# Performance work log

Hardware: AMD Instinct MI355X
Metric: run time of the kernel (lower is better)

Reference implementation:

```python
"""One layer of a hybrid decoder trunk with parallel head groups (Hymba-style).

Per layer (pre-RMSNorm everywhere, plain residual adds):
  x = x + 0.5 * SwiGLU_1(RMSNorm(x))                       # macaron half-step FFN (before mixing)
  h = RMSNorm(x)
  [attn_q|attn_k|attn_v|m_q|m_k|m_v|m_o|m_i|m_f] = h @ W_in  # ONE combined input projection
  y_A = differential attention (4 heads, NoPE, causal, 128-query blocks)
  y_B = mLSTM matrix memory (4 heads, causal conv on q/k, exp input gate,
        sigmoid forget gate, max stabiliser, chunkwise-parallel scan)
  x = x + concat(y_A, y_B) @ W_out                         # ONE output projection
  x = x + 0.5 * SwiGLU_2(RMSNorm(x))                       # macaron half-step FFN (after mixing)
out = RMSNorm_final(x)

Inputs: x (BATCH, SEQ, D_MODEL) float32 plus per-layer parameters stacked on a
leading DEPTH axis. Output: (BATCH, SEQ, D_MODEL).
"""
import math
import jax, jax.numpy as jnp
from jax import lax
import numpy as np

D_MODEL = 2048
BATCH = 1
SEQ = 16384
DEPTH = 1

D_MIX = D_MODEL
A_HEADS = 4
A_HEAD_DIM = 128
A_VDIM = 2 * A_HEAD_DIM
A_WIDTH = A_HEADS * A_VDIM
Q_BLOCK = 128
M_HEADS = 4
M_QK_DIM = 128
M_VDIM = 256
M_WIDTH = M_HEADS * M_VDIM
M_CHUNK = 128
CONV_K = 4
GATE_CAP = 15.0
D_FF = 256 * ((8 * D_MODEL // 3 + 255) // 256)
EPS = 1e-6

SPLIT_SIZES = [
    A_HEADS * 2 * A_HEAD_DIM,
    A_HEADS * 2 * A_HEAD_DIM,
    A_WIDTH,
    M_HEADS * M_QK_DIM,
    M_HEADS * M_QK_DIM,
    M_WIDTH,
    M_WIDTH,
    M_HEADS,
    M_HEADS,
]
N_IN = sum(SPLIT_SIZES)


def rmsnorm(x, g):
    x32 = x.astype(jnp.float32)
    y = x32 * lax.rsqrt(jnp.mean(x32 * x32, axis=-1, keepdims=True) + EPS)
    return (y * g.astype(jnp.float32)).astype(x.dtype)


def swiglu(h, w_gate, w_up, w_down):
    return (jax.nn.silu(h @ w_gate) * (h @ w_up)) @ w_down


def diff_attention(q, k, v, lam, head_gain, lam_init):
    B, S = q.shape[0], q.shape[1]
    nb = S // Q_BLOCK
    q = q * (A_HEAD_DIM ** -0.5)
    qb = q.reshape(B, nb, Q_BLOCK, A_HEADS, 2, A_HEAD_DIM).transpose(1, 0, 2, 3, 4, 5)
    kpos = jnp.arange(S)

    def block(args):
        qi, i = args
        s = jnp.einsum('bqhcd,bkhcd->bhcqk', qi, k).astype(jnp.float32)
        qpos = i * Q_BLOCK + jnp.arange(Q_BLOCK)
        mask = kpos[None, :] <= qpos[:, None]
        a = jax.nn.softmax(jnp.where(mask, s, -jnp.inf), axis=-1)
        w = a[:, :, 0] - lam * a[:, :, 1]
        return jnp.einsum('bhqk,bkhe->bqhe', w.astype(v.dtype), v)

    o = lax.map(block, (qb, jnp.arange(nb)))
    o = o.transpose(1, 0, 2, 3, 4).reshape(B, S, A_HEADS, A_VDIM)
    o = rmsnorm(o, head_gain) * (1.0 - lam_init)
    return o.reshape(B, S, A_WIDTH)


def causal_dwconv(x, w, b):
    y = lax.conv_general_dilated(
        x, w.astype(x.dtype), window_strides=(1,), padding=[(CONV_K - 1, 0)],
        dimension_numbers=('NWC', 'WIO', 'NWC'), feature_group_count=x.shape[-1])
    return y + b.astype(x.dtype)


def mlstm_chunkwise(q, k, v, i_pre, f_pre):
    B, S = q.shape[0], q.shape[1]
    nc = S // M_CHUNK
    L = M_CHUNK
    q = q.astype(jnp.float32) * (M_QK_DIM ** -0.5)
    k = k.astype(jnp.float32)
    v = v.astype(jnp.float32)

    def to_chunks(t):
        return t.reshape(B, nc, L, M_HEADS, t.shape[-1]).transpose(1, 0, 3, 2, 4)

    def gate_chunks(t):
        return t.reshape(B, nc, L, M_HEADS).transpose(1, 0, 3, 2)

    log_f = jax.nn.log_sigmoid(f_pre)
    xs = (to_chunks(q), to_chunks(k), to_chunks(v), gate_chunks(i_pre), gate_chunks(log_f))
    tri = jnp.tril(jnp.ones((L, L), dtype=bool))

    def step(carry, inp):
        C, n, m = carry
        qc, kc, vc, ig, lf = inp
        b = jnp.cumsum(lf, axis=-1)
        d_log = b[..., :, None] - b[..., None, :] + ig[..., None, :]
        d_log = jnp.where(tri, d_log, -jnp.inf)
        inter = b + m[..., None]
        m_t = jnp.maximum(inter, jnp.max(d_log, axis=-1))
        s_w = jnp.einsum('bhtd,bhsd->bhts', qc, kc) * jnp.exp(d_log - m_t[..., None])
        g = jnp.exp(inter - m_t)
        num = g[..., None] * jnp.einsum('bhtd,bhde->bhte', qc, C) + jnp.einsum('bhts,bhse->bhte', s_w, vc)
        den = g * jnp.einsum('bhtd,bhd->bht', qc, n) + jnp.sum(s_w, axis=-1)
        den = jnp.maximum(jnp.abs(den), jnp.exp(-m_t))
        h = num / den[..., None]
        b_last = b[..., -1]
        w_log = b_last[..., None] - b + ig
        m_new = jnp.maximum(b_last + m, jnp.max(w_log, axis=-1))
        ws = jnp.exp(w_log - m_new[..., None])
        g_state = jnp.exp(b_last + m - m_new)
        C_new = g_state[..., None, None] * C + jnp.einsum('bhs,bhsd,bhse->bhde', ws, kc, vc)
        n_new = g_state[..., None] * n + jnp.einsum('bhs,bhsd->bhd', ws, kc)
        return (C_new, n_new, m_new), h

    init = (jnp.zeros((B, M_HEADS, M_QK_DIM, M_VDIM), jnp.float32),
            jnp.zeros((B, M_HEADS, M_QK_DIM), jnp.float32),
            jnp.zeros((B, M_HEADS), jnp.float32))
    _, h = lax.scan(step, init, xs)
    return h.transpose(1, 0, 3, 2, 4).reshape(B, S, M_HEADS, M_VDIM)


def setup_inputs(seed: int = 0) -> dict:
    key = jax.random.key(seed)
    ks = jax.random.split(key, 24)
    f32 = jnp.float32

    def nrm(k, shape, scale):
        return jax.random.normal(k, shape, f32) * scale

    def gain(k, shape):
        return 1.0 + 0.02 * jax.random.normal(k, shape, f32)

    f_bias = jnp.linspace(3.0, 6.0, M_HEADS, dtype=f32)[None, :] + nrm(ks[13], (DEPTH, M_HEADS), 0.1)
    return {
        'x': nrm(ks[0], (BATCH, SEQ, D_MODEL), 1.0),
        'ffn1_norm': gain(ks[1], (DEPTH, D_MODEL)),
        'ffn1_w_gate': nrm(ks[2], (DEPTH, D_MODEL, D_FF), D_MODEL ** -0.5),
        'ffn1_w_up': nrm(ks[3], (DEPTH, D_MODEL, D_FF), D_MODEL ** -0.5),
        'ffn1_w_down': nrm(ks[4], (DEPTH, D_FF, D_MODEL), D_FF ** -0.5),
        'mix_norm': gain(ks[5], (DEPTH, D_MODEL)),
        'w_in': nrm(ks[6], (DEPTH, D_MODEL, N_IN), D_MODEL ** -0.5),
        'lam_q1': nrm(ks[7], (DEPTH, A_HEAD_DIM), 0.1),
        'lam_k1': nrm(ks[8], (DEPTH, A_HEAD_DIM), 0.1),
        'lam_q2': nrm(ks[9], (DEPTH, A_HEAD_DIM), 0.1),
        'lam_k2': nrm(ks[10], (DEPTH, A_HEAD_DIM), 0.1),
        'attn_head_norm': gain(ks[11], (DEPTH, A_HEADS, A_VDIM)),
        'conv_w': nrm(ks[12], (DEPTH, CONV_K, 1, 2 * M_HEADS * M_QK_DIM), CONV_K ** -0.5),
        'conv_b': nrm(ks[14], (DEPTH, 2 * M_HEADS * M_QK_DIM), 0.01),
        'b_igate': nrm(ks[15], (DEPTH, M_HEADS), 0.1),
        'b_fgate': f_bias,
        'mlstm_head_norm': gain(ks[16], (DEPTH, M_HEADS, M_VDIM)),
        'w_out': nrm(ks[17], (DEPTH, D_MIX, D_MODEL), D_MIX ** -0.5),
        'ffn2_norm': gain(ks[18], (DEPTH, D_MODEL)),
        'ffn2_w_gate': nrm(ks[19], (DEPTH, D_MODEL, D_FF), D_MODEL ** -0.5),
        'ffn2_w_up': nrm(ks[20], (DEPTH, D_MODEL, D_FF), D_MODEL ** -0.5),
        'ffn2_w_down': nrm(ks[21], (DEPTH, D_FF, D_MODEL), D_FF ** -0.5),
        'final_norm': gain(ks[22], (D_MODEL,)),
    }


def reference(x, ffn1_norm, ffn1_w_gate, ffn1_w_up, ffn1_w_down, mix_norm, w_in,
              lam_q1, lam_k1, lam_q2, lam_k2, attn_head_norm, conv_w, conv_b,
              b_igate, b_fgate, mlstm_head_norm, w_out, ffn2_norm, ffn2_w_gate,
              ffn2_w_up, ffn2_w_down, final_norm):
    B, S, _ = x.shape
    split_idx = list(np.cumsum(SPLIT_SIZES)[:-1])
    for l in range(DEPTH):
        x = x + 0.5 * swiglu(rmsnorm(x, ffn1_norm[l]), ffn1_w_gate[l], ffn1_w_up[l], ffn1_w_down[l])

        h = rmsnorm(x, mix_norm[l])
        a_q, a_k, a_v, m_q, m_k, m_v, m_o, m_i, m_f = jnp.split(h @ w_in[l], split_idx, axis=-1)

        lam_init = 0.8 - 0.6 * math.exp(-0.3 * l)
        lam = (jnp.exp(jnp.sum(lam_q1[l].astype(jnp.float32) * lam_k1[l].astype(jnp.float32)))
               - jnp.exp(jnp.sum(lam_q2[l].astype(jnp.float32) * lam_k2[l].astype(jnp.float32)))
               + lam_init)
        y_a = diff_attention(
            a_q.reshape(B, S, A_HEADS, 2, A_HEAD_DIM),
            a_k.reshape(B, S, A_HEADS, 2, A_HEAD_DIM),
            a_v.reshape(B, S, A_HEADS, A_VDIM),
            lam, attn_head_norm[l], lam_init)

        qk = jax.nn.silu(causal_dwconv(jnp.concatenate([m_q, m_k], axis=-1), conv_w[l], conv_b[l]))
        mq, mk = jnp.split(qk, 2, axis=-1)
        i_pre = m_i.astype(jnp.float32) + b_igate[l].astype(jnp.float32)
        f_pre = m_f.astype(jnp.float32) + b_fgate[l].astype(jnp.float32)
        i_pre = GATE_CAP * jnp.tanh(i_pre / GATE_CAP)
        f_pre = GATE_CAP * jnp.tanh(f_pre / GATE_CAP)
        hm = mlstm_chunkwise(
            mq.reshape(B, S, M_HEADS, M_QK_DIM),
            mk.reshape(B, S, M_HEADS, M_QK_DIM),
            m_v.reshape(B, S, M_HEADS, M_VDIM),
            i_pre, f_pre)
        hm = rmsnorm(hm, mlstm_head_norm[l]).reshape(B, S, M_WIDTH).astype(x.dtype)
        y_b = hm * jax.nn.sigmoid(m_o)

        x = x + jnp.concatenate([y_a, y_b], axis=-1) @ w_out[l]

        x = x + 0.5 * swiglu(rmsnorm(x, ffn2_norm[l]), ffn2_w_gate[l], ffn2_w_up[l], ffn2_w_down[l])
    return rmsnorm(x, final_norm)
```

## Files before the change

### kernel.hip

```cpp
#include <hip/hip_runtime.h>
#include <hip/hip_bf16.h>
#include <hip/hip_cooperative_groups.h>
#include <cstdio>
#include <cstdint>
namespace cg = cooperative_groups;

#ifndef MK_SPLIT
#define MK_SPLIT 0
#endif

namespace pg8 {
#define PG8_LAS __attribute__((address_space(3)))
typedef unsigned short bf16_t;
typedef short bf16x8 __attribute__((ext_vector_type(8)));
typedef float f32x4 __attribute__((ext_vector_type(4)));
typedef unsigned u32x4 __attribute__((ext_vector_type(4)));
constexpr int BM = 256, BK = 64, HALF = 128, HTB = HALF * BK * 2  , STAGE_BYTES = 8 * HTB, NXCD = 8, WGM = 8;

__host__ __device__ __forceinline__ int lds_byte(int r, int c) { const int st = (r >> 4) * 2 + (c >> 5), rr = r & 15, cc = c & 31, ob = rr * 64 + cc * 2; return st * 1024 + (ob ^ (((ob >> 9) & 1) << 5)); }
__host__ __device__ __forceinline__ void stage_rc(int b, int& R, int& C) { const int st = b / 1024, sb = b % 1024, swz = sb ^ (((sb >> 9) & 1) << 5); R = (st >> 1) * 16 + swz / 64; C = (st & 1) * 32 + (swz % 64) / 2; }
__host__ __device__ __forceinline__ int perm32(int rho) { const int n = rho >> 4, i = rho & 15; return 8 * (i >> 2) + 4 * n + (i & 3); }

struct Unit { int pm, pn; };
struct Gemm { const bf16_t* A; const bf16_t* Bt; int M, N, K; };
// ... 653 lines not shown
    for (int d0 = 0; d0 < 8; ++d0) qr[d0] = load8<bf16>(c.Q + (size_t)(rg * 32 + r32) * 128 + d0 * 16 + hi * 8);
    float m_reg = -1e30f, l_reg = 0.f; f32x16 o[4] = {};
    bf16x8 sk0, sk1, sa0, sa1, sb0, sb1;
    constexpr float C2 = 1.4426950408889634f * SCALE;
#define A4_G(base, kb, rows) (*(const bf16x8*)((const char*)((base) + (size_t)((kb) + (rows)) * 128) + so))
#define A4_LOAD(kb) do { sk0 = A4_G(c.K, kb, 0); sk1 = A4_G(c.K, kb, 32); sa0 = A4_G(c.V0, kb, 0); sa1 = A4_G(c.V0, kb, 32); sb0 = A4_G(c.V1, kb, 0); sb1 = A4_G(c.V1, kb, 32); } while (0)
#define A4_WRITE(buf) do { *(bf16x8*)(K_lds + (buf) * SHM_K + kws) = sk0; *(bf16x8*)(K_lds + (buf) * SHM_K + kws + 32 * 256) = sk1; \
        *(bf16x8*)(V_lds + (buf) * 2 * SHM_V + vst0) = sa0; *(bf16x8*)(V_lds + (buf) * 2 * SHM_V + vst1) = sa1; \
        *(bf16x8*)(V_lds + (buf) * 2 * SHM_V + SHM_V + vst0) = sb0; *(bf16x8*)(V_lds + (buf) * 2 * SHM_V + SHM_V + vst1) = sb1; } while (0)
#define A4_VMW() asm volatile("s_waitcnt vmcnt(0)" ::: "memory")
#define A4_PK(P, B_, OUT) do { unsigned a0_ = cvtpk(P[B_+0], P[B_+1]), a1_ = cvtpk(P[B_+2], P[B_+3]), b0_ = cvtpk(P[B_+4], P[B_+5]), b1_ = cvtpk(P[B_+6], P[B_+7]); \
        auto r0_ = __builtin_amdgcn_permlane32_swap(a0_, b0_, false, false); auto r1_ = __builtin_amdgcn_permlane32_swap(a1_, b1_, false, false); \
        u32x4 w_ = {r0_[0], r1_[0], r0_[1], r1_[1]}; OUT = *reinterpret_cast<bf16x8*>(&w_); } while (0)
#define A5_QK(T, KB) do { p = f32x16{}; \
        { const char* kb_[4]; \
          _Pragma("unroll") for (int dd = 0; dd < 4; ++dd) kb_[dd] = K_lds + (KB) * SHM_K + vh * (32 * 256) + KSWZ(r32, (dd * 16 + hi * 8) * 2); \
          _Pragma("unroll") for (int d0 = 0; d0 < 8; ++d0) { const bf16x8 b_ = *reinterpret_cast<const bf16x8*>(kb_[d0 & 3] + (d0 >> 2) * 128); p = __builtin_amdgcn_mfma_f32_32x32x16_bf16(b_, qr[d0], p, 0, 0, 0); } } } while (0)
#define A5_MAX(T) do { \
        if (64 * (T) + 32 * vh + 31 > qlo) { const int dq_ = qm - 64 * (T) - 32 * vh; \
            _Pragma("unroll") for (int r = 0; r < 16; ++r) { const int cc_ = (r & 3) + 8 * (r >> 2); if ((unsigned)(dq_ - cc_) >= 16384u) p[r] = -__builtin_inff(); } } \
        pmax_ = p[0]; \
        _Pragma("unroll") for (int r = 1; r < 16; ++r) pmax_ = fmaxf(pmax_, p[r]); \
        { auto rr_ = __builtin_amdgcn_permlane32_swap(__float_as_uint(pmax_), __float_as_uint(pmax_), false, false); pmax_ = fmaxf(__uint_as_float(rr_[0]), __uint_as_float(rr_[1])); } \
        if (hi == 0) XM[vh * 32 + r32] = pmax_; } while (0)
#define A5_SOFTMAX() do { \
        pmax_ = fmaxf(pmax_, XM[(vh ^ 1) * 32 + r32]); \
        float mn_; \
        if (__builtin_expect(__all((pmax_ - m_reg) * SCALE <= THR), 1)) { mn_ = m_reg; alpha_ = 1.f; } \
        else { mn_ = fmaxf(m_reg, pmax_); alpha_ = __builtin_amdgcn_exp2f((m_reg - mn_) * C2); m_reg = mn_; } \
        { const float mnL_ = -mn_ * C2; float ps_ = 0.f; \
          _Pragma("unroll") for (int r = 0; r < 16; ++r) { p[r] = __builtin_amdgcn_exp2f(fmaf(p[r], C2, mnL_)); ps_ += p[r]; } \
          auto rr_ = __builtin_amdgcn_permlane32_swap(__float_as_uint(ps_), __float_as_uint(ps_), false, false); ps_ = __uint_as_float(rr_[0]) + __uint_as_float(rr_[1]); \
          l_reg = l_reg * alpha_ + ps_; } \
        A4_PK(p, 0, pm0_); A4_PK(p, 8, pm1_); \
        *(bf16x8*)(X + vh * 2048 + lane * 16) = pm0_; *(bf16x8*)(X + vh * 2048 + 1024 + lane * 16) = pm1_; \
        if (hi == 0) AL[r32] = alpha_; } while (0)
    f32x16 p; float pmax_, alpha_ = 1.f; bf16x8 pm0_, pm1_;
    A4_LOAD(0); A4_VMW(); A4_WRITE(0); A4_LOAD(64); A4_VMW(); A4_WRITE(1); if (2 < NT) A4_LOAD(128);
    __syncthreads();
    A5_QK(0, 0); A5_MAX(0);
    __syncthreads();
    A5_SOFTMAX();
    __syncthreads();
#define A5_STEP(t, B) do { \
        bf16x8 pa0, pa1, pa2, pa3; \
        { const bf16x8 po0_ = *(const bf16x8*)(X + (vh ^ 1) * 2048 + lane * 16), po1_ = *(const bf16x8*)(X + (vh ^ 1) * 2048 + 1024 + lane * 16); \
          if (vh == 0) { pa0 = pm0_; pa1 = pm1_; pa2 = po0_; pa3 = po1_; } else { pa0 = po0_; pa1 = po1_; pa2 = pm0_; pa3 = pm1_; } } \
        const bool more1_ = (t) + 1 < NT; \
        if (more1_) A5_QK((t) + 1, (B) ^ 1); \
        if (__any(alpha_ < 1.f)) { \
            _Pragma("unroll") for (int d_ = 0; d_ < 4; ++d_) _Pragma("unroll") for (int r = 0; r < 16; ++r) o[d_][r] *= AL[crow(r, hi)]; } \
        pv_tile<2 * (B), false>(o, vb0, pa0, pa1, pa2, pa3, true); \
        if (more1_) { A5_MAX((t) + 1); \
            __syncthreads(); \
            if ((t) + 2 < NT) { A4_VMW(); A4_WRITE(B); if ((t) + 3 < NT) A4_LOAD(((t) + 3) * 64); } \
            A5_SOFTMAX(); \
            __syncthreads(); } \
    } while (0)
    for (int t = 0; t < NT; t += 2) { A5_STEP(t, 0); A5_STEP(t + 1, 1); }
    __syncthreads();
    if (hi == 0) XL[vh * 32 + r32] = l_reg;
    __syncthreads();
    float rli[16];
#pragma unroll
    for (int r = 0; r < 16; ++r) rli[r] = __builtin_amdgcn_rcpf(XL[crow(r, hi)] + XL[32 + crow(r, hi)]);
    bf16* Ow = c.O + (size_t)(rg * 32) * LDO + vh * 128;
#pragma unroll
    for (int r = 0; r < 16; ++r) { const int orow = crow(r, hi);
#pragma unroll
        for (int d0 = 0; d0 < 4; ++d0) { const float v = o[d0][r] * rli[r]; const float vn = __shfl_xor(v, 1);
            if ((r32 & 1) == 0) *(unsigned*)(Ow + (size_t)orow * LDO + d0 * 32 + r32) = cvtpk(v, vn); } }
    __syncthreads();
#undef A4_G
#undef A4_LOAD
#undef A4_WRITE
#undef A4_VMW
#undef A4_PK
#undef A5_QK
#undef A5_MAX
#undef A5_SOFTMAX
#undef A5_STEP
}

}

constexpr int S_ = 16384, DM = 2048, FF = 5632, NIN = 6152, NINP = 6144, PLD = 3072;
constexpr int NWAVES = 8, NTHR = 512;
constexpr int C_MQ = 0, C_MK = 512, C_MV = 1024, C_MO = 2048;
constexpr size_t MiB = 1u << 20, KiB = 1u << 10;
constexpr size_t WS_ROWSS1 = 0, WS_ROWSS2 = 64 * KiB, WS_SC = 192 * KiB  , WS_DN = 256 * KiB, WS_GATES = 512 * KiB;
constexpr size_t WS_BAR = 128 * KiB;
constexpr size_t WS_WGU = 1 * MiB, WS_WD = 45 * MiB, WS_WIN = 67 * MiB, WS_WOUT = 92 * MiB;
constexpr size_t WS_XN = 100 * MiB;
constexpr size_t WS_BIG = 164 * MiB;
constexpr size_t WS_Y = 356 * MiB;
constexpr size_t WS_CT = 420 * MiB;
constexpr size_t WS_QC = 452 * MiB, WS_KC = 468 * MiB;
constexpr size_t WS_NST = 484 * MiB;
constexpr size_t WS_GW = 484 * MiB + 512 * KiB;
constexpr size_t WS_END = 485 * MiB;
constexpr int LDS_BYTES = 147456;

#define LAS __attribute__((address_space(3)))
typedef unsigned short bfu;
typedef unsigned v4u __attribute__((ext_vector_type(4)));
typedef unsigned v2u __attribute__((ext_vector_type(2)));
typedef float f32x4 __attribute__((ext_vector_type(4)));
typedef short bf16x8 __attribute__((ext_vector_type(8)));
#define MFMA16(a, b, c) __builtin_amdgcn_mfma_f32_16x16x32_bf16(a, b, c, 0, 0, 0)
#define LDS_WAIT() asm volatile("s_waitcnt lgkmcnt(0)" ::: "memory")
__device__ __forceinline__ unsigned f2bf(float f) { unsigned u = __builtin_bit_cast(unsigned, f); return (u + 0x7fffu + ((u >> 16) & 1u)) >> 16; }
__device__ __forceinline__ unsigned pk2(float lo, float hi) { return f2bf(lo) | (f2bf(hi) << 16); }
__device__ __forceinline__ float bf2f(unsigned b) { return __builtin_bit_cast(float, b << 16); }
__device__ __forceinline__ int mk_lane() { return (int)(__builtin_amdgcn_mbcnt_hi(~0u, __builtin_amdgcn_mbcnt_lo(~0u, 0u)) & 63u); }
__device__ __forceinline__ float wave_sum(float v) {
#pragma unroll
    for (int o = 1; o < 64; o <<= 1) v += __shfl_xor(v, o);
    return v;
}
__device__ __forceinline__ float silu(float x) { return x / (1.0f + __expf(-x)); }

__device__ __forceinline__ void cvt_item(const float* __restrict__ W, int ldw, int ncols, const float* __restrict__ gain, bfu* WT, int K, int dst_row0, int k0, int n0, LAS float* scr, int lane) {
    const int nq = (lane & 15) * 4, kr = lane >> 4, n = n0 + nq;
#pragma unroll 8
    for (int i = 0; i < 16; ++i) { const int kk = 4 * i + kr; f32x4 v = (f32x4){0.f, 0.f, 0.f, 0.f};
        if (n < ncols) v = *(const f32x4*)(W + (size_t)(k0 + kk) * ldw + n);
        if (gain) v = v * gain[k0 + kk];
        LAS float* d = scr + kk * 65 + nq; d[0] = v[0]; d[1] = v[1]; d[2] = v[2]; d[3] = v[3]; }
    LDS_WAIT(); asm volatile("" ::: "memory");
    const int c = lane & 7;
#pragma unroll
    for (int j = 0; j < 8; ++j) { const int nn = (lane >> 3) + 8 * j; const LAS float* s = scr + (8 * c) * 65 + nn;
        v4u o; o.x = pk2(s[0 * 65], s[1 * 65]); o.y = pk2(s[2 * 65], s[3 * 65]); o.z = pk2(s[4 * 65], s[5 * 65]); o.w = pk2(s[6 * 65], s[7 * 65]);
        *(v4u*)(WT + (size_t)(dst_row0 + nn) * K + k0 + 8 * c) = o; }
    LDS_WAIT(); asm volatile("" ::: "memory");
}
__device__ __forceinline__ void cvt_ffn_item(int it, const float* wg, const float* wu, const float* wd, const float* gain, bfu* Wgu, bfu* Wd, LAS float* scr, int lane) {
    if (it < 2 * 2816) { const int up = it >= 2816; const int r = up ? it - 2816 : it; const int kb = r / 88, nb = r % 88, n0 = nb * 64;
        cvt_item(up ? wu : wg, FF, FF, gain, Wgu, DM, 256 * (n0 >> 7) + (n0 & 127) + (up ? 128 : 0), kb * 64, n0, scr, lane); }
    else { const int r = it - 2 * 2816; const int kb = r / 32, nb = r % 32; cvt_item(wd, DM, DM, nullptr, Wd, FF, nb * 64, kb * 64, nb * 64, scr, lane); }
}

constexpr int GWP = 4112;
__device__ __forceinline__ void gates_rows(LAS unsigned char* lds, const bfu* __restrict__ XB, const float* __restrict__ rowss, const float* __restrict__ b_i, const float* __restrict__ b_f, float* GATES, int rb, int wave, int lane) {
    const int fr = lane & 15, fq = lane >> 4, rg = wave & 3, kh = wave >> 2;
    const LAS unsigned char* wl = lds + 16384;
    const bfu* xp = XB + (size_t)(rb * 64 + rg * 16 + fr) * DM + kh * 1024 + 8 * fq;
    f32x4 acc = (f32x4){0.f, 0.f, 0.f, 0.f};
    for (int k0 = 0; k0 < 32; k0 += 16) {
        bf16x8 xa[16];
#pragma unroll
        for (int ks = 0; ks < 16; ++ks) xa[ks] = *(const bf16x8*)(xp + (k0 + ks) * 32);
#pragma unroll
        for (int ks = 0; ks < 16; ++ks) { const bf16x8 wb = *(const LAS bf16x8*)(wl + fr * GWP + (kh * 1024 + (k0 + ks) * 32 + 8 * fq) * 2); acc = MFMA16(xa[ks], wb, acc); }
    }
    LAS f32x4* red = (LAS f32x4*)lds;
    if (kh == 1) red[rg * 64 + lane] = acc;
    __syncthreads();
    if (kh == 0 && fr < 8) {
        const f32x4 o = red[rg * 64 + lane]; const float bias = fr < 4 ? b_i[fr] : b_f[fr - 4];
#pragma unroll
        for (int j = 0; j < 4; ++j) { const int row = rb * 64 + rg * 16 + 4 * fq + j;
            const float pre = (acc[j] + o[j]) / sqrtf(rowss[row] * (1.0f / DM) + 1e-6f) + bias; const float capped = 15.0f * tanhf(pre * (1.0f / 15.0f));
            GATES[(size_t)row * 8 + fr] = fr < 4 ? capped : -log1pf(expf(-capped)); }
    }
    __syncthreads();
// ... 216 lines not shown
    for (int j = 0; j < 4; ++j) { const int t = 16 * wid + 4 * fq + j; g4[j] = fa[256 + t]; den[j] = fmaxf(fabsf(g4[j] * fa[512 + t] + rsum[j]), fa[384 + t]); }
#pragma unroll
    for (int nt = 0; nt < 16; ++nt)
#pragma unroll
        for (int j = 0; j < 4; ++j) num[nt][j] *= g4[j];
    __syncthreads();
#pragma unroll
    for (int nt = 0; nt < 8; ++nt)
#pragma unroll
        for (int j = 0; j < 4; ++j) *(LAS unsigned short*)(Ks + (16 * wid + 4 * fq + j) * MP + (16 * nt + fr) * 2) = (unsigned short)f2bf(sa[nt][j]);
    for (int task = tid; task < 4096; task += NTHR) {
        const int sidx = task & 127, e0 = (task >> 7) * 8;
        const v4u v = *(const v4u*)(PROJ + (size_t)(row0 + sidx) * PLD + C_MV + h * 256 + e0);
        LAS unsigned short* d = (LAS unsigned short*)(BUF + e0 * MP + sidx * 2);
        d[0 * (MP / 2)] = (unsigned short)(v.x & 0xffffu); d[1 * (MP / 2)] = (unsigned short)(v.x >> 16); d[2 * (MP / 2)] = (unsigned short)(v.y & 0xffffu); d[3 * (MP / 2)] = (unsigned short)(v.y >> 16);
        d[4 * (MP / 2)] = (unsigned short)(v.z & 0xffffu); d[5 * (MP / 2)] = (unsigned short)(v.z >> 16); d[6 * (MP / 2)] = (unsigned short)(v.w & 0xffffu); d[7 * (MP / 2)] = (unsigned short)(v.w >> 16);
    }
    __syncthreads();
#pragma unroll
    for (int ks = 0; ks < 4; ++ks) { const bf16x8 pa = *(const LAS bf16x8*)(Ks + (16 * wid + fr) * MP + (32 * ks + 8 * fq) * 2);
#pragma unroll
        for (int nt = 0; nt < 16; ++nt) { const bf16x8 b = *(const LAS bf16x8*)(BUF + (16 * nt + fr) * MP + (32 * ks + 8 * fq) * 2); num[nt] = MFMA16(pa, b, num[nt]); if ((nt & 3) == 3) __builtin_amdgcn_sched_barrier(0); } }
    float ssq[4];
#pragma unroll
    for (int j = 0; j < 4; ++j) { const float rd = 1.0f / den[j]; float s = 0.f;
#pragma unroll
        for (int nt = 0; nt < 16; ++nt) { const float v = num[nt][j] * rd; num[nt][j] = v; s += v * v; }
        s += __shfl_xor(s, 1); s += __shfl_xor(s, 2); s += __shfl_xor(s, 4); s += __shfl_xor(s, 8); ssq[j] = 1.0f / sqrtf(s * (1.0f / 256.0f) + 1e-6f); }
    __syncthreads();
    LAS float* HS = (LAS float*)(lds + 4096);
#pragma unroll
    for (int nt = 0; nt < 16; ++nt)
#pragma unroll
        for (int j = 0; j < 4; ++j) HS[(16 * wid + 4 * fq + j) * 260 + 16 * nt + fr] = num[nt][j] * ssq[j];
    __syncthreads();
    for (int task = tid; task < 4096; task += NTHR) {
        const int r = task >> 5, c8 = (task & 31) * 8; const size_t row = (size_t)(row0 + r);
        const f32x4 h0 = *(const LAS f32x4*)(HS + r * 260 + c8), h1 = *(const LAS f32x4*)(HS + r * 260 + c8 + 4);
        const f32x4 g0 = *(const f32x4*)(hgain + h * 256 + c8), g1 = *(const f32x4*)(hgain + h * 256 + c8 + 4);
        const v4u mo = *(const v4u*)(PROJ + row * PLD + C_MO + h * 256 + c8);
        v4u o;
        o.x = pk2(h0[0] * g0[0] / (1.0f + __expf(-bf2f(mo.x & 0xffffu))), h0[1] * g0[1] / (1.0f + __expf(-bf2f(mo.x >> 16))));
        o.y = pk2(h0[2] * g0[2] / (1.0f + __expf(-bf2f(mo.y & 0xffffu))), h0[3] * g0[3] / (1.0f + __expf(-bf2f(mo.y >> 16))));
        o.z = pk2(h1[0] * g1[0] / (1.0f + __expf(-bf2f(mo.z & 0xffffu))), h1[1] * g1[1] / (1.0f + __expf(-bf2f(mo.z >> 16))));
        o.w = pk2(h1[2] * g1[2] / (1.0f + __expf(-bf2f(mo.w & 0xffffu))), h1[3] * g1[3] / (1.0f + __expf(-bf2f(mo.w >> 16))));
        *(v4u*)(Y + row * DM + 1024 + h * 256 + c8) = o;
    }
    __syncthreads();
}

__device__ __forceinline__ att::BlockRef<att::bf16, att::bf16> att_ref(int i, int pass, const bfu* PROJ, bfu* OATT) {
    int ph, x;
    if (gridDim.x == 256) { ph = ((i >> 8) & 1) * 8 + (blockIdx.x & 7); x = blockIdx.x >> 3; }
    else { ph = (i >> 5) & 15; x = i & 31; }
    const int qb = pass ? 63 - x : x, h = ph >> 2, c = (ph >> 1) & 1, vh = ph & 1;
    att::BlockRef<att::bf16, att::bf16> r;
    constexpr size_t MSZ = (size_t)16384 * 128;
    r.Q = (const att::bf16*)(PROJ + (size_t)(2 * h + c) * MSZ + (size_t)qb * 256 * 128);
    r.K = (const att::bf16*)(PROJ + (size_t)(8 + 2 * h + c) * MSZ);
    r.V = (const att::bf16*)(PROJ + (size_t)(16 + 2 * h + vh) * MSZ);
    r.O = (att::bf16*)(OATT + (size_t)qb * 256 * 2048 + h * 512 + c * 256 + vh * 128);
    r.P0 = qb * 256;
    return r;
}
__device__ __forceinline__ void attn_phase(char* lds, const bfu* PROJ, bfu* OATT, const int TOTAL, const int mk_wave) {
    using namespace att;
    int i = blockIdx.x; if (i >= TOTAL) return;
    int pass = 0;
    BlockRef<bf16, bf16> cur = att_ref(i, 0, PROJ, OATT);
    Seam<bf16> S;
    causal_swa_prime<bf16, bf16>(cur, S_, lds, S, mk_wave);
    for (;;) {
        const bool more_pass = pass == 0, more_item = i + (int)gridDim.x < TOTAL, last = !more_pass && !more_item;
        int in_ = i, passn = pass + 1;
        if (!more_pass) { passn = 0; in_ = more_item ? i + (int)gridDim.x : i; }
        const BlockRef<bf16, bf16> nxt = last ? cur : att_ref(in_, passn, PROJ, OATT);
        causal_swa_block<bf16, bf16>(cur, nxt, S_, S_, lds, S, mk_wave);
        if (last) break;
        cur = nxt; i = in_; pass = passn;
    }
}

#ifndef ATTN2
#define ATTN2 4
#endif
__device__ __forceinline__ att::A2Ref att2_ref(int i, int pass, const bfu* PROJ, bfu* OATT) {
    int hc, x;
    if (gridDim.x == 256) { hc = blockIdx.x & 7; x = ((i >> 8) & 1) * 32 + (blockIdx.x >> 3); }
    else { hc = (i >> 6) & 7; x = i & 63; }
    const int qb = pass ? 127 - x : x, h = hc >> 1, c = hc & 1;
    constexpr size_t MSZ = (size_t)16384 * 128;
    att::A2Ref r;
    r.Q = (const att::bf16*)(PROJ + (size_t)(2 * h + c) * MSZ + (size_t)qb * 128 * 128);
    r.K = (const att::bf16*)(PROJ + (size_t)(8 + 2 * h + c) * MSZ);
    r.V0 = (const att::bf16*)(PROJ + (size_t)(16 + 2 * h) * MSZ); r.V1 = (const att::bf16*)(PROJ + (size_t)(16 + 2 * h + 1) * MSZ);
    r.O = (att::bf16*)(OATT + (size_t)qb * 128 * 2048 + h * 512 + c * 256);
    r.P0 = qb * 128;
    return r;
}
__device__ __forceinline__ void attn2_phase(char* lds, const bfu* PROJ, bfu* OATT, const int TOTAL, const int mk_wave) {
    for (int i = blockIdx.x; i < TOTAL; i += gridDim.x)
        for (int pass = 0; pass < 2; ++pass) { const att::A2Ref r = att2_ref(i, pass, PROJ, OATT); if (ATTN2 == 4) att::attn5_block(r, lds, mk_wave); else if (ATTN2 == 3) att::attn4_block(r, lds, mk_wave); else if (ATTN2 == 2) att::attn3_block(r, lds, mk_wave); else att::attn2_block(r, lds, mk_wave); }
}

__global__ void __launch_bounds__(NTHR, 2) mega_fwd(Args args) {
    extern __shared__ __attribute__((aligned(16))) unsigned char lds_raw[];
    LAS unsigned char* lds = (LAS unsigned char*)lds_raw;
    const int wave = __builtin_amdgcn_readfirstlane((int)threadIdx.x >> 6);
    const int G = gridDim.x, gw = blockIdx.x * NWAVES + wave, NGW = G * NWAVES;
#define AS4 __attribute__((address_space(4)))
#define PH_BEGIN int koff_ = 0; asm volatile("" : "+s"(koff_)); const AS4 char* kp_ = (const AS4 char*)__builtin_amdgcn_kernarg_segment_ptr() + koff_; \
    unsigned char* ws = *(unsigned char* const AS4*)(kp_ + 192); float* out = *(float* const AS4*)(kp_ + 184); (void)out; (void)ws; const int lane = mk_lane(), tid = wave * 64 + lane; (void)tid; (void)lane;
#define KIN(i) (*(const float* const AS4*)(kp_ + 8 * (i)))
#define Wgu ((bfu*)(ws + WS_WGU))
#define Wd ((bfu*)(ws + WS_WD))
#define Win ((bfu*)(ws + WS_WIN))
#define Wout ((bfu*)(ws + WS_WOUT))
#define XN ((bfu*)(ws + WS_XN))
#define BIG ((bfu*)(ws + WS_BIG))
#define Y ((bfu*)(ws + WS_Y))
#define CT ((bfu*)(ws + WS_CT))
#define QC ((bfu*)(ws + WS_QC))
#define KC ((bfu*)(ws + WS_KC))
#define NST ((float*)(ws + WS_NST))
#define rowss1 ((float*)(ws + WS_ROWSS1))
#define rowss2 ((float*)(ws + WS_ROWSS2))
#define SC ((float*)(ws + WS_SC))
#define DN ((float*)(ws + WS_DN))
#define GATES ((float*)(ws + WS_GATES))
#define DELTA ((float*)(ws + WS_XN))
#define OATT ((bfu*)(ws + WS_XN))
#define PROJM (BIG + (size_t)24 * 16384 * 128)
    const int lo = args.ph_lo, hi = args.ph_hi;
    if (hi - lo > 1) {
        if (wave == 0 && mk_lane() == 0) { volatile LAS unsigned* st = (volatile LAS unsigned*)(lds + LDS_BYTES - 64); st[0] = 0u; st[1] = 0u;
            (void)xb_add(&((unsigned*)(args.ws + WS_BAR))[XB_XCNT(xb_xcc_id())], 1u); }
        __syncthreads();
    }
#ifndef PHMASK
#define PHMASK 0xfff
#endif
#define IN(k) (((PHMASK >> (k)) & 1) && lo <= (k) && (k) < hi)
#ifndef PROBE_MASK
#define PROBE_MASK 0
#endif
#define NREP(k) (((PROBE_MASK >> (k)) & 1) ? 2 : 1)
#define STAGGER_DELAY(N) do { const int sn_ = (int)((blockIdx.x >> 3) & 3) * (N); for (int sd_ = 0; sd_ < sn_; ++sd_) __builtin_amdgcn_s_sleep(85); } while (0)
#define SYNC(k) do { if (IN(k) && IN((k) + 1)) { if (lo < 0) cg::this_grid().sync();     \
        { int kb_ = 0; asm volatile("" : "+s"(kb_)); unsigned char* wsb_ = *(unsigned char* const AS4*)((const AS4 char*)__builtin_amdgcn_kernarg_segment_ptr() + kb_ + 192); \
               xcd_barrier((unsigned*)(wsb_ + WS_BAR), (volatile LAS unsigned*)(lds + LDS_BYTES - 64), wave == 0 && mk_lane() == 0); \
               if ((PROBE_MASK >> 14) & 1) xcd_barrier((unsigned*)(wsb_ + WS_BAR), (volatile LAS unsigned*)(lds + LDS_BYTES - 64), wave == 0 && mk_lane() == 0); } } } while (0)

    if (IN(0)) for (int rep_ = 0; rep_ < NREP(0); ++rep_) { PH_BEGIN
        const float* x = KIN(0);
        LAS float* scr = (LAS float*)(lds + wave * 16640);
        constexpr int I_FFN = 3 * 2816, I_IN = 32 * 96, I_OUT = 32 * 32;
        for (int it = gw; it < I_FFN + I_IN + I_OUT; it += NGW) {
            if (it < I_FFN) cvt_ffn_item(it, KIN(2), KIN(3), KIN(4), KIN(1), Wgu, Wd, scr, lane);
            else if (it < I_FFN + I_IN) { const int r = it - I_FFN, kb = r / 96, nb = r % 96; cvt_item(KIN(6), NIN, NIN, KIN(5), Win, DM, nb * 64, kb * 64, nb * 64, scr, lane); }
            else { const int r = it - I_FFN - I_IN, kb = r / 32, nb = r % 32; cvt_item(KIN(17), DM, DM, nullptr, Wout, DM, nb * 64, kb * 64, nb * 64, scr, lane); }
        }
        for (int m = gw; m < S_; m += NGW) {
            const f32x4* xr = (const f32x4*)(x + (size_t)m * DM) + lane; f32x4 v[8]; float s = 0.f;
#pragma unroll
            for (int j = 0; j < 8; ++j) { v[j] = xr[64 * j]; s += (v[j][0] * v[j][0] + v[j][1] * v[j][1]) + (v[j][2] * v[j][2] + v[j][3] * v[j][3]); }
            const float rs = 1.0f / sqrtf(wave_sum(s) * (1.0f / DM) + 1e-6f);
            v2u* o8 = (v2u*)(XN + (size_t)m * DM) + lane;
#pragma unroll
            for (int j = 0; j < 8; ++j) { v2u w; w.x = pk2(v[j][0] * rs, v[j][1] * rs); w.y = pk2(v[j][2] * rs, v[j][3] * rs); o8[64 * j] = w; }
        }
        for (int i = blockIdx.x * NTHR + tid; i < 2 * S_; i += G * NTHR) rowss1[i] = 0.f;
        for (int k = blockIdx.x * NTHR + tid; k < DM + 8; k += G * NTHR) {
            unsigned char* gwp = ws + WS_GW; f32x4 w0 = (f32x4){0.f, 0.f, 0.f, 0.f}, w1 = w0;
            if (k < DM) { const float gk = KIN(5)[k]; w0 = *(const f32x4*)(KIN(6) + (size_t)k * NIN + 6144) * gk; w1 = *(const f32x4*)(KIN(6) + (size_t)k * NIN + 6148) * gk; }
#pragma unroll
            for (int j = 0; j < 4; ++j) { *(unsigned short*)(gwp + j * GWP + k * 2) = (unsigned short)f2bf(w0[j]); *(unsigned short*)(gwp + (4 + j) * GWP + k * 2) = (unsigned short)f2bf(w1[j]);
                *(unsigned short*)(gwp + (8 + j) * GWP + k * 2) = 0; *(unsigned short*)(gwp + (12 + j) * GWP + k * 2) = 0; }
        }
    }
    SYNC(0);
    if (IN(1)) { PH_BEGIN
        pg8::Gemm g{XN, Wgu, S_, 2 * FF, DM}; pg8::StaticOrder So; So.init(S_, 2 * FF, G, (int)blockIdx.x);
        pg8::EpiSwiGLU E{BIG, FF, nullptr, 0.f};
        STAGGER_DELAY(1); for (int rep_ = 0; rep_ < NREP(1); ++rep_) pg8::gemm_phase<pg8::EpiSwiGLU, pg8::StaticOrder, true, true>(lds, g, So, E, wave);
    }
// ... 116 lines not shown
```

Measured before the change: 4.032 ms.

## Add software-pipelined attention block overlapping next-tile QK with current PV

Adds attn6_block, a new differential-attention inner loop that computes the QK scores and softmax for tile t+1 while the PV product for tile t runs. It double-buffers the probability and row-max scratch in LDS and splits K and V prefetch so each is issued at a different point in the step. It also uses a lazy max-rescale that only rescales the output accumulator when the row max grows past a threshold. The goal is to hide LDS, exp and barrier latency and drop one sync per tile, at the cost of more registers and LDS and a more intricate ordering of buffer reuse. It is made the default by setting ATTN2 to 5.

```diff
diff --git a/kernel.hip b/kernel.hip
--- a/kernel.hip
+++ b/kernel.hip
@@ -759,6 +759,126 @@
 #undef A5_STEP
 }
 
+constexpr int A6_XS = 8192 + 1024;
+constexpr int A6_LDS = A2_X + 4 * A6_XS + 8 * 128;
+__device__ __forceinline__ void attn6_block(const A2Ref& c, char* lds, const int mk_wave) {
+    int lane_ = (int)(__builtin_amdgcn_mbcnt_hi(~0u, __builtin_amdgcn_mbcnt_lo(~0u, 0u)) & 63u); asm volatile("" : "+v"(lane_));
+    const int lane = lane_ & 63, wid = mk_wave & 7, tid = wid * 64 + lane, r32 = lane & 31, hi = lane >> 5, rg = wid & 3, vh = wid >> 2;
+    char* V_lds = lds + A2_V; char* K_lds = lds + A2_K; char* X = lds + A2_X + rg * A6_XS;
+    float* XM = (float*)(X + 8192); float* XL = XM + 128; float* AL = (float*)(lds + A2_X + 4 * A6_XS + wid * 128);
+    const int NT = (c.P0 + 127) / 64 + 1;
+    const int qlo = c.P0 + rg * 32, qm = qlo + r32 - 4 * hi;
+    const int sr = tid >> 4, sc = (tid & 15) * 8, vst0 = v_st(sr, sc), vst1 = v_st(32 + sr, sc), kws = KSWZ(sr, sc * 2);
+    const unsigned so = (unsigned)(sr * 128 + sc) * 2u;
+    const int vb0 = (int)(uintptr_t)V_lds + vh * SHM_V + v_rd_base(lane);
+    bf16x8 qr[8];
+#pragma unroll
+    for (int d0 = 0; d0 < 8; ++d0) qr[d0] = load8<bf16>(c.Q + (size_t)(rg * 32 + r32) * 128 + d0 * 16 + hi * 8);
+    float m_reg = -1e30f, l_reg = 0.f; f32x16 o[4] = {};
+    bf16x8 sk0, sk1, sa0, sa1, sb0, sb1;
+    constexpr float C2 = 1.4426950408889634f * SCALE;
+#define A4_G(base, kb, rows) (*(const bf16x8*)((const char*)((base) + (size_t)((kb) + (rows)) * 128) + so))
+#define A4_LOAD(kb) do { sk0 = A4_G(c.K, kb, 0); sk1 = A4_G(c.K, kb, 32); sa0 = A4_G(c.V0, kb, 0); sa1 = A4_G(c.V0, kb, 32); sb0 = A4_G(c.V1, kb, 0); sb1 = A4_G(c.V1, kb, 32); } while (0)
+#define A4_WRITE(buf) do { *(bf16x8*)(K_lds + (buf) * SHM_K + kws) = sk0; *(bf16x8*)(K_lds + (buf) * SHM_K + kws + 32 * 256) = sk1; \
+        *(bf16x8*)(V_lds + (buf) * 2 * SHM_V + vst0) = sa0; *(bf16x8*)(V_lds + (buf) * 2 * SHM_V + vst1) = sa1; \
+        *(bf16x8*)(V_lds + (buf) * 2 * SHM_V + SHM_V + vst0) = sb0; *(bf16x8*)(V_lds + (buf) * 2 * SHM_V + SHM_V + vst1) = sb1; } while (0)
+#define A6_LOADK(kb) do { sk0 = A4_G(c.K, kb, 0); sk1 = A4_G(c.K, kb, 32); } while (0)
+#define A6_LOADV(kb) do { sa0 = A4_G(c.V0, kb, 0); sa1 = A4_G(c.V0, kb, 32); sb0 = A4_G(c.V1, kb, 0); sb1 = A4_G(c.V1, kb, 32); } while (0)
+#define A6_WRITEK(buf) do { *(bf16x8*)(K_lds + (buf) * SHM_K + kws) = sk0; *(bf16x8*)(K_lds + (buf) * SHM_K + kws + 32 * 256) = sk1; } while (0)
+#define A6_WRITEV(buf) do { *(bf16x8*)(V_lds + (buf) * 2 * SHM_V + vst0) = sa0; *(bf16x8*)(V_lds + (buf) * 2 * SHM_V + vst1) = sa1; \
+        *(bf16x8*)(V_lds + (buf) * 2 * SHM_V + SHM_V + vst0) = sb0; *(bf16x8*)(V_lds + (buf) * 2 * SHM_V + SHM_V + vst1) = sb1; } while (0)
+#define A4_VMW() asm volatile("s_waitcnt vmcnt(0)" ::: "memory")
+#define A4_PK(P, B_, OUT) do { unsigned a0_ = cvtpk(P[B_+0], P[B_+1]), a1_ = cvtpk(P[B_+2], P[B_+3]), b0_ = cvtpk(P[B_+4], P[B_+5]), b1_ = cvtpk(P[B_+6], P[B_+7]); \
+        auto r0_ = __builtin_amdgcn_permlane32_swap(a0_, b0_, false, false); auto r1_ = __builtin_amdgcn_permlane32_swap(a1_, b1_, false, false); \
+        u32x4 w_ = {r0_[0], r1_[0], r0_[1], r1_[1]}; OUT = *reinterpret_cast<bf16x8*>(&w_); } while (0)
+#define A5_QK(T, KB) do { p = f32x16{}; \
+        { const char* kb_[4]; \
+          _Pragma("unroll") for (int dd = 0; dd < 4; ++dd) kb_[dd] = K_lds + (KB) * SHM_K + vh * (32 * 256) + KSWZ(r32, (dd * 16 + hi * 8) * 2); \
+          _Pragma("unroll") for (int d0 = 0; d0 < 8; ++d0) { const bf16x8 b_ = *reinterpret_cast<const bf16x8*>(kb_[d0 & 3] + (d0 >> 2) * 128); p = __builtin_amdgcn_mfma_f32_32x32x16_bf16(b_, qr[d0], p, 0, 0, 0); } } } while (0)
+#define A5_MAX(T) do { \
+        if (64 * (T) + 32 * vh + 31 > qlo) { const int dq_ = qm - 64 * (T) - 32 * vh; \
+            _Pragma("unroll") for (int r = 0; r < 16; ++r) { const int cc_ = (r & 3) + 8 * (r >> 2); if ((unsigned)(dq_ - cc_) >= 16384u) p[r] = -__builtin_inff(); } } \
+        pmax_ = p[0]; \
+        _Pragma("unroll") for (int r = 1; r < 16; ++r) pmax_ = fmaxf(pmax_, p[r]); \
+        { auto rr_ = __builtin_amdgcn_permlane32_swap(__float_as_uint(pmax_), __float_as_uint(pmax_), false, false); pmax_ = fmaxf(__uint_as_float(rr_[0]), __uint_as_float(rr_[1])); } \
+        if (hi == 0) XM[vh * 32 + r32] = pmax_; } while (0)
+#define A5_SOFTMAX() do { \
+        pmax_ = fmaxf(pmax_, XM[(vh ^ 1) * 32 + r32]); \
+        float mn_; \
+        if (__builtin_expect(__all((pmax_ - m_reg) * SCALE <= THR), 1)) { mn_ = m_reg; alpha_ = 1.f; } \
+        else { mn_ = fmaxf(m_reg, pmax_); alpha_ = __builtin_amdgcn_exp2f((m_reg - mn_) * C2); m_reg = mn_; } \
+        { const float mnL_ = -mn_ * C2; float ps_ = 0.f; \
+          _Pragma("unroll") for (int r = 0; r < 16; ++r) { p[r] = __builtin_amdgcn_exp2f(fmaf(p[r], C2, mnL_)); ps_ += p[r]; } \
+          auto rr_ = __builtin_amdgcn_permlane32_swap(__float_as_uint(ps_), __float_as_uint(ps_), false, false); ps_ = __uint_as_float(rr_[0]) + __uint_as_float(rr_[1]); \
+          l_reg = l_reg * alpha_ + ps_; } \
+        A4_PK(p, 0, pm0_); A4_PK(p, 8, pm1_); \
+        *(bf16x8*)(X + vh * 2048 + lane * 16) = pm0_; *(bf16x8*)(X + vh * 2048 + 1024 + lane * 16) = pm1_; \
+        if (hi == 0) AL[r32] = alpha_; } while (0)
+    f32x16 p; float pmax_, alpha_ = 1.f; bf16x8 pm0_, pm1_;
+    A4_LOAD(0); A4_VMW(); A4_WRITE(0); A6_LOADK(64); A4_VMW(); A6_WRITEK(1); A6_LOADV(64); if (2 < NT) A6_LOADK(128);
+    __syncthreads();
+    A5_QK(0, 0); A5_MAX(0);
+    __syncthreads();
+    A5_SOFTMAX();
+    __syncthreads();
+#define A6_STEP(t, B) do { \
+        bf16x8 pa0, pa1, pa2, pa3; \
+        { const bf16x8 po0_ = *(const bf16x8*)(X + (B) * 4096 + (vh ^ 1) * 2048 + lane * 16), po1_ = *(const bf16x8*)(X + (B) * 4096 + (vh ^ 1) * 2048 + 1024 + lane * 16); \
+          if (vh == 0) { pa0 = pm0_; pa1 = pm1_; pa2 = po0_; pa3 = po1_; } else { pa0 = po0_; pa1 = po1_; pa2 = pm0_; pa3 = pm1_; } } \
+        const float cand_ = fmaxf(pmax_, XM[(B) * 64 + (vh ^ 1) * 32 + r32]);                         \
+        const bool more1_ = (t) + 1 < NT; \
+        if (more1_) { A4_VMW(); A6_WRITEV((B) ^ 1); if ((t) + 2 < NT) A6_LOADV(((t) + 2) * 64); }     \
+        if (more1_) A5_QK((t) + 1, (B) ^ 1); \
+        pv_tile<2 * (B), false>(o, vb0, pa0, pa1, pa2, pa3, true); \
+        if (!__all((cand_ - m_reg) * SCALE <= THR)) {                                      \
+            const float mn_ = fmaxf(m_reg, cand_), al_ = __builtin_amdgcn_exp2f((m_reg - mn_) * C2); m_reg = mn_; l_reg *= al_; \
+            if (hi == 0) AL[r32] = al_; asm volatile("s_waitcnt lgkmcnt(0)" ::: "memory"); \
+            _Pragma("unroll") for (int d_ = 0; d_ < 4; ++d_) _Pragma("unroll") for (int r = 0; r < 16; ++r) o[d_][r] *= AL[crow(r, hi)]; } \
+        if (more1_) { \
+            if (64 * ((t) + 1) + 32 * vh + 31 > qlo) { const int dq_ = qm - 64 * ((t) + 1) - 32 * vh; \
+                _Pragma("unroll") for (int r = 0; r < 16; ++r) { const int cc_ = (r & 3) + 8 * (r >> 2); if ((unsigned)(dq_ - cc_) >= 16384u) p[r] = -__builtin_inff(); } } \
+            pmax_ = p[0]; \
+            _Pragma("unroll") for (int r = 1; r < 16; ++r) pmax_ = fmaxf(pmax_, p[r]); \
+            { auto rr_ = __builtin_amdgcn_permlane32_swap(__float_as_uint(pmax_), __float_as_uint(pmax_), false, false); pmax_ = fmaxf(__uint_as_float(rr_[0]), __uint_as_float(rr_[1])); } \
+            { const float mnL_ = -m_reg * C2; float ps_ = 0.f; \
+              _Pragma("unroll") for (int r = 0; r < 16; ++r) { p[r] = __builtin_amdgcn_exp2f(fmaf(p[r], C2, mnL_)); ps_ += p[r]; } \
+              auto rr_ = __builtin_amdgcn_permlane32_swap(__float_as_uint(ps_), __float_as_uint(ps_), false, false); ps_ = __uint_as_float(rr_[0]) + __uint_as_float(rr_[1]); \
+              l_reg += ps_; } \
+            A4_PK(p, 0, pm0_); A4_PK(p, 8, pm1_); \
+            *(bf16x8*)(X + ((B) ^ 1) * 4096 + vh * 2048 + lane * 16) = pm0_; *(bf16x8*)(X + ((B) ^ 1) * 4096 + vh * 2048 + 1024 + lane * 16) = pm1_; \
+            if (hi == 0) XM[((B) ^ 1) * 64 + vh * 32 + r32] = pmax_; \
+            if ((t) + 2 < NT) { A6_WRITEK(B); if ((t) + 3 < NT) A6_LOADK(((t) + 3) * 64); }     \
+            __syncthreads(); } \
+    } while (0)
+    for (int t = 0; t < NT; t += 2) { A6_STEP(t, 0); A6_STEP(t + 1, 1); }
+    __syncthreads();
+    if (hi == 0) XL[vh * 32 + r32] = l_reg;
+    __syncthreads();
+    float rli[16];
+#pragma unroll
+    for (int r = 0; r < 16; ++r) rli[r] = __builtin_amdgcn_rcpf(XL[crow(r, hi)] + XL[32 + crow(r, hi)]);
+    bf16* Ow = c.O + (size_t)(rg * 32) * LDO + vh * 128;
+#pragma unroll
+    for (int r = 0; r < 16; ++r) { const int orow = crow(r, hi);
+#pragma unroll
+        for (int d0 = 0; d0 < 4; ++d0) { const float v = o[d0][r] * rli[r]; const float vn = __shfl_xor(v, 1);
+            if ((r32 & 1) == 0) *(unsigned*)(Ow + (size_t)orow * LDO + d0 * 32 + r32) = cvtpk(v, vn); } }
+    __syncthreads();
+#undef A4_G
+#undef A4_LOAD
+#undef A4_WRITE
+#undef A4_VMW
+#undef A4_PK
+#undef A5_QK
+#undef A5_MAX
+#undef A5_SOFTMAX
+#undef A6_STEP
+#undef A6_WRITEK
+#undef A6_LOADK
+#undef A6_LOADV
+#undef A6_WRITEV
+}
+
 }
 
 constexpr int S_ = 16384, DM = 2048, FF = 5632, NIN = 6152, NINP = 6144, PLD = 3072;
@@ -1141,7 +1261,7 @@
 }
 
 #ifndef ATTN2
-#define ATTN2 4
+#define ATTN2 5
 #endif
 __device__ __forceinline__ att::A2Ref att2_ref(int i, int pass, const bfu* PROJ, bfu* OATT) {
     int hc, x;
@@ -1159,7 +1279,7 @@
 }
 __device__ __forceinline__ void attn2_phase(char* lds, const bfu* PROJ, bfu* OATT, const int TOTAL, const int mk_wave) {
     for (int i = blockIdx.x; i < TOTAL; i += gridDim.x)
-        for (int pass = 0; pass < 2; ++pass) { const att::A2Ref r = att2_ref(i, pass, PROJ, OATT); if (ATTN2 == 4) att::attn5_block(r, lds, mk_wave); else if (ATTN2 == 3) att::attn4_block(r, lds, mk_wave); else if (ATTN2 == 2) att::attn3_block(r, lds, mk_wave); else att::attn2_block(r, lds, mk_wave); }
+        for (int pass = 0; pass < 2; ++pass) { const att::A2Ref r = att2_ref(i, pass, PROJ, OATT); if (ATTN2 == 5) att::attn6_block(r, lds, mk_wave); else if (ATTN2 == 4) att::attn5_block(r, lds, mk_wave); else if (ATTN2 == 3) att::attn4_block(r, lds, mk_wave); else if (ATTN2 == 2) att::attn3_block(r, lds, mk_wave); else att::attn2_block(r, lds, mk_wave); }
 }
 
 __global__ void __launch_bounds__(NTHR, 2) mega_fwd(Args args) {
```

New measurement: 3.944 ms. -2.2%, faster.
